# Optimization experiments

Hardware: AMD Instinct MI355X
Metric: run time of the kernel (lower is better)

## Reference

```python
import jax
import jax.numpy as jnp
from jax import lax

D_MODEL = 1024
BATCH = 8
SEQ = 2048
DEPTH = 2

N_MEM = 256
EXPAND = 2
D_INNER = EXPAND * D_MODEL
D_XATTN = D_INNER // 4
XATTN_HEADS = 4
XATTN_HEAD_DIM = D_XATTN // XATTN_HEADS
D_MIX = D_INNER - D_XATTN

MLSTM_HEADS = 4
MLSTM_HEAD_DIM = D_MIX // MLSTM_HEADS
MLSTM_CONV = 4
QKV_BLOCK = 4
N_QKV_BLOCKS = D_MIX // QKV_BLOCK
MLSTM_CHUNK = 64
ML_IN_W = D_MIX + D_XATTN + D_INNER

RWKV_HEAD_DIM = 64
RWKV_HEADS = D_MIX // RWKV_HEAD_DIM
DECAY_RANK = 64
ICLR_RANK = 64
VRES_RANK = 32
GATE_RANK = 128
RW_SHIFT_W = 3 * D_MIX + DECAY_RANK + ICLR_RANK + VRES_RANK + GATE_RANK
RW_IN_W = RW_SHIFT_W + D_XATTN + D_INNER

N_MLSTM = (DEPTH + 1) // 2
N_RWKV = DEPTH // 2

RMS_EPS = 1e-6
MHLN_EPS = 1e-5
RWKV_GN_EPS = 64e-5
L2_EPS = 1e-12


def rms_norm(x, g):
    xf = x.astype(jnp.float32)
    y = xf * lax.rsqrt(jnp.mean(xf * xf, axis=-1, keepdims=True) + RMS_EPS)
    return (y * g.astype(jnp.float32)).astype(x.dtype)


def head_norm(x, n_heads, eps):
    xf = x.astype(jnp.float32).reshape(x.shape[:-1] + (n_heads, -1))
    mu = jnp.mean(xf, axis=-1, keepdims=True)
    var = jnp.mean(jnp.square(xf - mu), axis=-1, keepdims=True)
    return ((xf - mu) * lax.rsqrt(var + eps)).reshape(x.shape)


def causal_dwconv(x, w, b):
    k_w, c = w.shape
    y = lax.conv_general_dilated(x, w[:, None, :].astype(x.dtype), window_strides=(1,),
                                 padding=[(k_w - 1, 0)], dimension_numbers=('NWC', 'WIO', 'NWC'),
                                 feature_group_count=c)
    return y + b.astype(x.dtype)


def blockdiag_linear(x, w):
    xb = x.reshape(x.shape[:-1] + w.shape[:2])
    return jnp.einsum('bsni,nio->bsno', xb, w.astype(x.dtype)).reshape(x.shape)


def token_shift_mix(p, mu):
    prev = jnp.pad(p, ((0, 0), (1, 0), (0, 0)))[:, :-1]
    return p + (prev - p) * mu.astype(p.dtype)


def mlstm_chunkwise(q, k, v, i_pre, logf):
    bsz, nh, seq, dh = q.shape
    n_chunks = seq // MLSTM_CHUNK

    def chunks(t):
        t = t.reshape(t.shape[:2] + (n_chunks, MLSTM_CHUNK) + t.shape[3:])
        return jnp.moveaxis(t, 2, 0)

    causal = jnp.tril(jnp.ones((MLSTM_CHUNK, MLSTM_CHUNK), dtype=bool))

    def step(carry, inp):
        c_st, n_st, m_st = carry
        qb, kb, vb, ib, fb = inp
        b = jnp.cumsum(fb, axis=-1)
        d_mat = jnp.where(causal, b[..., :, None] - b[..., None, :] + ib[..., None, :], -jnp.inf)
        inter = b + m_st[..., None]
        m_t = jnp.maximum(jnp.max(d_mat, axis=-1), inter)
        s = jnp.einsum('bhtd,bhsd->bhts', qb, kb) * jnp.exp(d_mat - m_t[..., None])
        g_in = jnp.exp(inter - m_t)
        num = jnp.einsum('bhts,bhse->bhte', s, vb) + g_in[..., None] * jnp.einsum('bhtd,bhde->bhte', qb, c_st)
        den = jnp.sum(s, axis=-1) + g_in * jnp.einsum('bhtd,bhd->bht', qb, n_st)
        h = num / jnp.maximum(jnp.abs(den), jnp.exp(-m_t))[..., None]
        b_last = b[..., -1]
        w_s = b_last[..., None] - b + ib
        m_new = jnp.maximum(b_last + m_st, jnp.max(w_s, axis=-1))
        kw = kb * jnp.exp(w_s - m_new[..., None])[..., None]
        g_old = jnp.exp(b_last + m_st - m_new)
        c_new = g_old[..., None, None] * c_st + jnp.einsum('bhsd,bhse->bhde', kw, vb)
        n_new = g_old[..., None] * n_st + jnp.sum(kw, axis=2)
        return (c_new, n_new, m_new), h

    init = (jnp.zeros((bsz, nh, dh, dh), jnp.float32), jnp.zeros((bsz, nh, dh), jnp.float32),
            jnp.zeros((bsz, nh), jnp.float32))
    _, hs = lax.scan(step, init, (chunks(q), chunks(k), chunks(v), chunks(i_pre), chunks(logf)))
    return jnp.moveaxis(hs, 0, 2).reshape(bsz, nh, seq, dh)


def mlstm_mixer(u, conv_w, conv_b, wq, wk, wv, w_gate, b_gate, mhn_g, skip):
    bsz, seq, _ = u.shape
    xc = jax.nn.silu(causal_dwconv(u, conv_w, conv_b))
    q = blockdiag_linear(xc, wq)
    k = blockdiag_linear(xc, wk)
    v = blockdiag_linear(u, wv)
    gates = (jnp.concatenate([q, k, v], axis=-1) @ w_gate.astype(u.dtype)).astype(jnp.float32) + b_gate
    i_pre = jnp.moveaxis(gates[..., :MLSTM_HEADS], -1, 1)
    logf = jax.nn.log_sigmoid(jnp.moveaxis(gates[..., MLSTM_HEADS:], -1, 1))

    def heads(t):
        return t.astype(jnp.float32).reshape(bsz, seq, MLSTM_HEADS, MLSTM_HEAD_DIM).transpose(0, 2, 1, 3)

    h = mlstm_chunkwise(heads(q), heads(k) * (MLSTM_HEAD_DIM ** -0.5), heads(v), i_pre, logf)
    h = h.transpose(0, 2, 1, 3).reshape(bsz, seq, D_MIX)
    h = head_norm(h, MLSTM_HEADS, MHLN_EPS) * mhn_g + skip * xc.astype(jnp.float32)
    return h, v


def wkv7_scan(r, w, k, v, a, b):
    bsz, _, nh, n = r.shape

    def step(state, inp):
        r_t, w_t, k_t, v_t, a_t, b_t = inp
        sa = jnp.einsum('bhij,bhj->bhi', state, a_t)
        state = (state * w_t[..., None, :] + sa[..., :, None] * b_t[..., None, :]
                 + v_t[..., :, None] * k_t[..., None, :])
        return state, jnp.einsum('bhij,bhj->bhi', state, r_t)

    s0 = jnp.zeros((bsz, nh, n, n), jnp.float32)
    xs = tuple(jnp.moveaxis(t, 1, 0) for t in (r, w, k, v, a, b))
    _, out = lax.scan(step, s0, xs)
    return jnp.moveaxis(out, 0, 1)


def rwkv7_mixer(p, v_first, w_lora2, w0, a_lora2, a0, v_lora2, v0, g_lora2, k_k, k_a, r_k, lnx_g, lnx_b):
    p = p.astype(jnp.float32)
    bsz, seq, _ = p.shape
    cuts = [D_MIX, 2 * D_MIX, 3 * D_MIX, 3 * D_MIX + DECAY_RANK, 3 * D_MIX + DECAY_RANK + ICLR_RANK,
            3 * D_MIX + DECAY_RANK + ICLR_RANK + VRES_RANK]
    r, k, v, wl, al, vl, gl = jnp.split(p, cuts, axis=-1)
    logw = -jax.nn.softplus(-(w0 + jnp.tanh(wl) @ w_lora2)) - 0.5
    decay = jnp.exp(-jnp.exp(logw))
    a = jax.nn.sigmoid(a0 + al @ a_lora2)
    v = v + (v_first.astype(jnp.float32) - v) * jax.nn.sigmoid(v0 + vl @ v_lora2)
    g = jax.nn.sigmoid(gl) @ g_lora2

    def heads(t):
        return t.reshape(bsz, seq, RWKV_HEADS, RWKV_HEAD_DIM)

    kk = heads(k * k_k)
    kk = kk / jnp.maximum(jnp.sqrt(jnp.sum(kk * kk, axis=-1, keepdims=True)), L2_EPS)
    k = k * (1.0 + (a - 1.0) * k_a)
    rh, kh, vh, ah = heads(r), heads(k), heads(v), heads(a)
    out = wkv7_scan(rh, heads(decay), kh, vh, -kk, kk * ah)
    out = head_norm(out.reshape(bsz, seq, D_MIX), RWKV_HEADS, RWKV_GN_EPS) * lnx_g + lnx_b
    bonus = jnp.sum(rh * kh * r_k, axis=-1, keepdims=True) * vh
    return (out + bonus.reshape(bsz, seq, D_MIX)) * g


def memory_attention(qm, mem_n, w_kv):
    bsz, seq, _ = qm.shape
    km, vm = jnp.split(mem_n @ w_kv.astype(mem_n.dtype), 2, axis=-1)
    q = qm.reshape(bsz, seq, XATTN_HEADS, XATTN_HEAD_DIM)
    km = km.reshape(bsz, -1, XATTN_HEADS, XATTN_HEAD_DIM)
    vm = vm.reshape(bsz, -1, XATTN_HEADS, XATTN_HEAD_DIM)
    s = jnp.einsum('bshd,bmhd->bhsm', q, km).astype(jnp.float32) * (XATTN_HEAD_DIM ** -0.5)
    pr = jax.nn.softmax(s, axis=-1)
    o = jnp.einsum('bhsm,bmhd->bshd', pr, vm.astype(jnp.float32))
    return o.reshape(bsz, seq, D_XATTN)


def setup_inputs(seed: int = 0) -> dict:
    key = jax.random.key(seed)
    ks = iter(jax.random.split(key, 48))
    f32 = jnp.float32

    def nrm(shape, scale):
        return jax.random.normal(next(ks), shape, f32) * scale

    def gain(shape):
        return 1.0 + nrm(shape, 0.02)

    x = nrm((BATCH, SEQ, D_MODEL), 1.0)
    mem = nrm((BATCH, N_MEM, D_MODEL), 1.0)
    norm_g = gain((DEPTH, D_MODEL))
    mem_norm_g = gain((DEPTH, D_MODEL))
    mem_kv_w = nrm((DEPTH, D_MODEL, 2 * D_XATTN), D_MODEL ** -0.5)
    w_out = nrm((DEPTH, D_INNER, D_MODEL), D_INNER ** -0.5)
    ml_w_in = nrm((N_MLSTM, D_MODEL, ML_IN_W), D_MODEL ** -0.5)
    ml_conv_w = nrm((N_MLSTM, MLSTM_CONV, D_MIX), MLSTM_CONV ** -0.5)
    ml_conv_b = nrm((N_MLSTM, D_MIX), 0.01)
    ml_wq = nrm((N_MLSTM, N_QKV_BLOCKS, QKV_BLOCK, QKV_BLOCK), QKV_BLOCK ** -0.5)
    ml_wk = nrm((N_MLSTM, N_QKV_BLOCKS, QKV_BLOCK, QKV_BLOCK), QKV_BLOCK ** -0.5)
    ml_wv = nrm((N_MLSTM, N_QKV_BLOCKS, QKV_BLOCK, QKV_BLOCK), QKV_BLOCK ** -0.5)
    ml_w_gate = nrm((N_MLSTM, 3 * D_MIX, 2 * MLSTM_HEADS), (3 * D_MIX) ** -0.5)
    fgate_bias = jnp.linspace(3.0, 6.0, MLSTM_HEADS, dtype=f32)
    ml_b_gate = jnp.concatenate([nrm((N_MLSTM, MLSTM_HEADS), 0.1),
                                 fgate_bias[None] + nrm((N_MLSTM, MLSTM_HEADS), 0.1)], axis=-1)
    ml_mhn_g = gain((N_MLSTM, D_MIX))
    ml_skip = gain((N_MLSTM, D_MIX))
    rw_w_in = nrm((N_RWKV, D_MODEL, RW_IN_W), D_MODEL ** -0.5)
    rw_mu = jax.random.uniform(next(ks), (N_RWKV, RW_SHIFT_W), f32, 0.0, 1.0)
    rw_w_lora2 = nrm((N_RWKV, DECAY_RANK, D_MIX), 0.5 * DECAY_RANK ** -0.5)
    chan = jnp.linspace(0.0, 1.0, D_MIX, dtype=f32)
    rw_w0 = (-6.5 + 5.0 * chan ** 0.85)[None] + nrm((N_RWKV, D_MIX), 0.1)
    rw_a_lora2 = nrm((N_RWKV, ICLR_RANK, D_MIX), 0.5 * ICLR_RANK ** -0.5)
    rw_a0 = nrm((N_RWKV, D_MIX), 0.1)
    rw_v_lora2 = nrm((N_RWKV, VRES_RANK, D_MIX), 0.5 * VRES_RANK ** -0.5)
    rw_v0 = 1.0 + nrm((N_RWKV, D_MIX), 0.1)
    rw_g_lora2 = nrm((N_RWKV, GATE_RANK, D_MIX), GATE_RANK ** -0.5)
    rw_k_k = 0.85 + nrm((N_RWKV, D_MIX), 0.02)
    rw_k_a = 1.0 + nrm((N_RWKV, D_MIX), 0.02)
    rw_r_k = -0.04 + nrm((N_RWKV, RWKV_HEADS, RWKV_HEAD_DIM), 0.02)
    rw_lnx_g = gain((N_RWKV, D_MIX))
    rw_lnx_b = nrm((N_RWKV, D_MIX), 0.01)
    final_g = gain((D_MODEL,))
    return {'x': x, 'mem': mem, 'norm_g': norm_g, 'mem_norm_g': mem_norm_g, 'mem_kv_w': mem_kv_w,
            'w_out': w_out, 'ml_w_in': ml_w_in, 'ml_conv_w': ml_conv_w, 'ml_conv_b': ml_conv_b,
            'ml_wq': ml_wq, 'ml_wk': ml_wk, 'ml_wv': ml_wv, 'ml_w_gate': ml_w_gate, 'ml_b_gate': ml_b_gate,
            'ml_mhn_g': ml_mhn_g, 'ml_skip': ml_skip, 'rw_w_in': rw_w_in, 'rw_mu': rw_mu,
            'rw_w_lora2': rw_w_lora2, 'rw_w0': rw_w0, 'rw_a_lora2': rw_a_lora2, 'rw_a0': rw_a0,
            'rw_v_lora2': rw_v_lora2, 'rw_v0': rw_v0, 'rw_g_lora2': rw_g_lora2, 'rw_k_k': rw_k_k,
            'rw_k_a': rw_k_a, 'rw_r_k': rw_r_k, 'rw_lnx_g': rw_lnx_g, 'rw_lnx_b': rw_lnx_b,
            'final_g': final_g}


# ... rest of the reference not shown
```

## Files before the change

### kernel.hip

```cpp
#include <hip/hip_runtime.h>
#include <cstdio>
#include <cstdint>

#define LAS __attribute__((address_space(3)))
typedef unsigned short bf16_t;
typedef short bf16x8 __attribute__((ext_vector_type(8)));
typedef short bf16x4 __attribute__((ext_vector_type(4)));
typedef float f32x4 __attribute__((ext_vector_type(4)));
typedef float f32x2 __attribute__((ext_vector_type(2)));
typedef unsigned u32x4 __attribute__((ext_vector_type(4)));
typedef unsigned u32x2 __attribute__((ext_vector_type(2)));

constexpr int NB = 8, SEQ = 2048, DM = 1024, NSEG = 4, SEGT = 512, MS = NB * SEGT;
constexpr int DMIX = 1536, DX = 512, DIN = 2048;
constexpr int ML_W = 4096, RW_SHIFT = 4896, RW_W = 7456;
constexpr int P1W = 5120, P2W = 2560;
constexpr size_t MiB = 1u << 20;
constexpr size_t OFF_WT0 = 0, OFF_WT1 = 8 * MiB, OFF_WO0T = 23 * MiB, OFF_WO1T = 27 * MiB, OFF_WKVT = 31 * MiB  ,
                 OFF_KMEM = 35 * MiB  , OFF_LORAT = 43 * MiB, OFF_MISC = 45 * MiB,
                 OFF_CST = 46 * MiB, OFF_NST = 65 * MiB, OFF_RST = 65 * MiB + 512 * 1024, OFF_H = 69 * MiB, OFF_VF = 77 * MiB,
                 OFF_SEG = 89 * MiB, OFF_MEMN = 248 * MiB;
constexpr size_t OFF_BAR = OFF_MISC, OFF_UTAIL = OFF_MISC + 64 * 1024, OFF_PTAIL = OFF_MISC + 256 * 1024;
constexpr size_t S0_P0 = 0, S0_Q = 32 * MiB, S0_K = 44 * MiB, S0_KT = 56 * MiB, S0_VT = 68 * MiB, S0_XC = 80 * MiB, S0_HRAW = 92 * MiB,
                 S0_YMEM = 116 * MiB, S0_Y = 120 * MiB, S0_GATE = 136 * MiB;
// ... 250 lines not shown
        } else {
            XB_SPIN(xb_ld(&bar[XB_XGEN(b.x)]) == gen, bar);
            __builtin_amdgcn_fence(__ATOMIC_ACQUIRE, "agent");
            asm volatile("s_waitcnt vmcnt(0)" ::: "memory");
        }
    }
    __syncthreads();
}

__device__ __forceinline__ void lds_barrier() { asm volatile("s_waitcnt lgkmcnt(0)" ::: "memory"); __builtin_amdgcn_s_barrier(); asm volatile("" ::: "memory"); }
struct Ctx { int tid, wv, lane, G, bid; LAS unsigned char* lds; unsigned char* seg; };

template <int MODE>
__device__ __forceinline__ void convT_tile(const Ctx& c, const float* src, int ldsrc, int Ksrc, int k0, int n0, bf16_t* dst, int ldd, int koff) {
    LAS float* tile = (LAS float*)c.lds;
    __syncthreads();
#pragma unroll
    for (int rep = 0; rep < 2; ++rep) {
        const int i = (c.tid >> 4) + 32 * rep, j4 = (c.tid & 15) * 4; const int n = n0 + j4; int sc = n;
        if (MODE == 1) sc = (n < RW_SHIFT) ? n : (n < P1W ? -1 : n - (P1W - RW_SHIFT));
        f32x4 v = (f32x4){0.f, 0.f, 0.f, 0.f};
        if (sc >= 0 && (k0 + i) < Ksrc) v = *(const f32x4*)(src + (size_t)(k0 + i) * ldsrc + sc);
        tile[i * 65 + j4 + 0] = v[0]; tile[i * 65 + j4 + 1] = v[1]; tile[i * 65 + j4 + 2] = v[2]; tile[i * 65 + j4 + 3] = v[3];
    }
    __syncthreads();
    { const int j = c.tid >> 3, i8 = (c.tid & 7) * 8;
      if (k0 + i8 < Ksrc) {
        u32x4 w; w.x = pk2(tile[(i8 + 0) * 65 + j], tile[(i8 + 1) * 65 + j]); w.y = pk2(tile[(i8 + 2) * 65 + j], tile[(i8 + 3) * 65 + j]);
        w.z = pk2(tile[(i8 + 4) * 65 + j], tile[(i8 + 5) * 65 + j]); w.w = pk2(tile[(i8 + 6) * 65 + j], tile[(i8 + 7) * 65 + j]);
        *(u32x4*)(dst + (size_t)(n0 + j) * ldd + koff + k0 + i8) = w; } }
}

__device__ __forceinline__ void rms_row_bf16(const float* src, const float* g, bf16_t* dst, int lane) {
    f32x4 v[4]; float ss = 0.f;
#pragma unroll
    for (int i = 0; i < 4; ++i) { v[i] = *(const f32x4*)(src + i * 256 + lane * 4); ss += v[i][0] * v[i][0] + v[i][1] * v[i][1] + v[i][2] * v[i][2] + v[i][3] * v[i][3]; }
    ss = wsum(ss); const float rs = rsqrtf(ss * (1.0f / 1024.0f) + 1e-6f);
#pragma unroll
    for (int i = 0; i < 4; ++i) { const f32x4 gg = *(const f32x4*)(g + i * 256 + lane * 4);
        u32x2 w; w.x = pk2(v[i][0] * rs * gg[0], v[i][1] * rs * gg[1]); w.y = pk2(v[i][2] * rs * gg[2], v[i][3] * rs * gg[3]);
        *(u32x2*)(dst + i * 256 + lane * 4) = w; }
}
__device__ __forceinline__ float add_slabs(const float* src, const bf16_t* slab, int r, int lane, f32x4 (&v)[4]) {
    float ss = 0.f;
#pragma unroll
    for (int i = 0; i < 4; ++i) { v[i] = *(const f32x4*)(src + i * 256 + lane * 4);
#pragma unroll
        for (int ks = 0; ks < 4; ++ks) { const u32x2 t = *(const u32x2*)(slab + ((size_t)ks * MS + r) * DM + i * 256 + lane * 4);
            v[i][0] += bflo(t.x); v[i][1] += bfhi(t.x); v[i][2] += bflo(t.y); v[i][3] += bfhi(t.y); }
        ss += v[i][0] * v[i][0] + v[i][1] * v[i][1] + v[i][2] * v[i][2] + v[i][3] * v[i][3]; }
    return wsum(ss);
}

__device__ __forceinline__ void phase_apre(const P& p, const Ctx& c, int seg) {
    bf16_t* H = (bf16_t*)(p.ws + OFF_H);
    for (int r = c.bid * 8 + c.wv; r < MS; r += c.G * 8) { const int b = r >> 9, tl = r & 511; const size_t grow = (size_t)b * SEQ + seg * SEGT + tl;
        rms_row_bf16(p.x + grow * DM, p.norm_g, H + (size_t)r * DM, c.lane); }
}
__device__ __forceinline__ void phase_a5(const P& p, const Ctx& c, int seg) {
    bf16_t* H = (bf16_t*)(p.ws + OFF_H); const bf16_t* slab = (const bf16_t*)(c.seg + S0_SLAB);
    for (int r = c.bid * 8 + c.wv; r < MS; r += c.G * 8) { const int b = r >> 9, tl = r & 511; const size_t grow = (size_t)b * SEQ + seg * SEGT + tl;
        f32x4 v[4]; const float ss = add_slabs(p.x + grow * DM, slab, r, c.lane, v); const float rs = rsqrtf(ss * (1.0f / 1024.0f) + 1e-6f);
#pragma unroll
        for (int i = 0; i < 4; ++i) { const f32x4 gg = *(const f32x4*)(p.norm_g + DM + i * 256 + c.lane * 4);
            *(f32x4*)(p.out + grow * DM + i * 256 + c.lane * 4) = v[i];
            u32x2 w; w.x = pk2(v[i][0] * rs * gg[0], v[i][1] * rs * gg[1]); w.y = pk2(v[i][2] * rs * gg[2], v[i][3] * rs * gg[3]);
            *(u32x2*)(H + (size_t)r * DM + i * 256 + c.lane * 4) = w; } }
}
__device__ __forceinline__ void phase_b5(const P& p, const Ctx& c, int seg) {
    const bf16_t* slab = (const bf16_t*)(c.seg + S1_SLAB);
    for (int r = c.bid * 8 + c.wv; r < MS; r += c.G * 8) { const int b = r >> 9, tl = r & 511; float* row = p.out + ((size_t)b * SEQ + seg * SEGT + tl) * DM;
        f32x4 v[4]; const float ss = add_slabs(row, slab, r, c.lane, v); const float rs = rsqrtf(ss * (1.0f / 1024.0f) + 1e-6f);
#pragma unroll
        for (int i = 0; i < 4; ++i) { const f32x4 gg = *(const f32x4*)(p.final_g + i * 256 + c.lane * 4); f32x4 o;
            o[0] = v[i][0] * rs * gg[0]; o[1] = v[i][1] * rs * gg[1]; o[2] = v[i][2] * rs * gg[2]; o[3] = v[i][3] * rs * gg[3]; *(f32x4*)(row + i * 256 + c.lane * 4) = o; } }
}

__device__ __forceinline__ void phase0(const P& p, const Ctx& c) {
    const int T0 = 16 * 64, T1 = 16 * 120, T2 = 32 * 16, T3 = 32 * 16, T4 = 16 * 16, T5 = 16 * 16, T6 = 24 * 5;
    const int TT = T0 + T1 + T2 + T3 + T4 + T5 + T6;
    for (int t = c.bid; t < TT; t += c.G) {
        int u = t;
        if (u < T0) { convT_tile<0>(c, p.ml_w_in, ML_W, 1024, (u & 15) * 64, (u >> 4) * 64, (bf16_t*)(p.ws + OFF_WT0), 1024, 0); continue; } u -= T0;
        if (u < T1) { convT_tile<1>(c, p.rw_w_in, RW_W, 1024, (u & 15) * 64, (u >> 4) * 64, (bf16_t*)(p.ws + OFF_WT1), 1024, 0); continue; } u -= T1;
        if (u < T2) { convT_tile<0>(c, p.w_out, DM, 2048, (u & 31) * 64, (u >> 5) * 64, (bf16_t*)(p.ws + OFF_WO0T), 2048, 0); continue; } u -= T2;
        if (u < T3) { convT_tile<0>(c, p.w_out + (size_t)DIN * DM, DM, 2048, (u & 31) * 64, (u >> 5) * 64, (bf16_t*)(p.ws + OFF_WO1T), 2048, 0); continue; } u -= T3;
        if (u < T4) { convT_tile<0>(c, p.mem_kv_w, DM, 1024, (u & 15) * 64, (u >> 4) * 64, (bf16_t*)(p.ws + OFF_WKVT), 1024, 0); continue; } u -= T4;
        if (u < T5) { convT_tile<0>(c, p.mem_kv_w + (size_t)DM * DM, DM, 1024, (u & 15) * 64, (u >> 4) * 64, (bf16_t*)(p.ws + OFF_WKVT + 2 * MiB), 1024, 0); continue; } u -= T5;
        { const int nt = u / 5, j = u % 5; bf16_t* L = (bf16_t*)(p.ws + OFF_LORAT);
          if (j == 0) convT_tile<0>(c, p.rw_w_lora2, DMIX, 64, 0, nt * 64, L, 288, 0);
          else if (j == 1) convT_tile<0>(c, p.rw_a_lora2, DMIX, 64, 0, nt * 64, L, 288, 64);
          else if (j == 2) convT_tile<0>(c, p.rw_v_lora2, DMIX, 32, 0, nt * 64, L, 288, 128);
          else convT_tile<0>(c, p.rw_g_lora2, DMIX, 128, (j - 3) * 64, nt * 64, L, 288, 160); }
    }
    for (int r = c.bid * 8 + c.wv; r < 2 * 2048; r += c.G * 8) { const int l = r >> 11, rr = r & 2047;
        rms_row_bf16(p.mem + (size_t)rr * DM, p.mem_norm_g + l * DM, (bf16_t*)(p.ws + OFF_MEMN) + (size_t)r * DM, c.lane); }
}

struct SchedA0 {
    const unsigned char* ws; unsigned char* seg; int G, c, nextra;
    __device__ __forceinline__ bool next(int i, pg8::Unit& u) const {
        const int L = i * G + c; if (L >= 256 + nextra) return false;
        if (L < 256) { int pm, pn; pg8::remap(L, 16, 16, pm, pn);
            u.A = (const char*)(ws + OFF_H) + (size_t)pm * 256 * 1024 * 2; u.B = (const char*)(ws + OFF_WT0) + (size_t)pn * 256 * 1024 * 2;
            u.O = (char*)(seg + S0_P0) + ((size_t)pm * 256 * ML_W + pn * 256) * 2; u.ldc = ML_W; return true; }
        const int e = L - 256, l = e >> 5, j = e & 31;
        const char* memn = (const char*)(ws + OFF_MEMN) + (size_t)l * 2048 * 1024 * 2; const char* wkv = (const char*)(ws + OFF_WKVT) + (size_t)l * 2 * MiB;
        char* kout = (char*)(ws + OFF_KMEM) + (size_t)l * 4 * MiB;
        if (j < 16) { const int pm = j >> 1, pn = j & 1;
// ... 16 lines not shown
};
struct SchedOut {
    const char* Y; const char* W; char* slab; int G, c;
    __device__ __forceinline__ bool next(int i, pg8::Unit& u) const {
        const int L = i * G + c; if (L >= 256) return false;
        const int ks = L >> 6; int pm, pn; pg8::remap(L & 63, 16, 4, pm, pn);
        u.A = Y + ((size_t)pm * 256 * DIN + ks * 512) * 2; u.B = W + ((size_t)pn * 256 * DIN + ks * 512) * 2;
        u.O = slab + (((size_t)ks * MS + pm * 256) * DM + pn * 256) * 2; u.ldc = DM; return true;
    }
};

__device__ __forceinline__ void phase_a1(const P& p, const Ctx& c, int seg) {
    const bf16_t* P0 = (const bf16_t*)(c.seg + S0_P0);
    bf16_t* Qb = (bf16_t*)(c.seg + S0_Q); bf16_t* Kb = (bf16_t*)(c.seg + S0_K); bf16_t* KT = (bf16_t*)(c.seg + S0_KT); bf16_t* VT = (bf16_t*)(c.seg + S0_VT);
    bf16_t* XC = (bf16_t*)(c.seg + S0_XC); bf16_t* VF = (bf16_t*)(p.ws + OFF_VF);
    float* IPRE = (float*)(c.seg + S0_GATE); float* LOGF = IPRE + 32 * SEGT;
    const bf16_t* UT = (const bf16_t*)(p.ws + OFF_UTAIL);
    LAS float* red = (LAS float*)c.lds;
    LAS bf16_t* kst = (LAS bf16_t*)(c.lds + 98304);
    LAS bf16_t* vst = kst + 1536 * 8;
    const int n = c.tid;
    float wq[4][4], wk[4][4], wv[4][4], G12[4][8], G3[4][8];
    if (n < 384) {
#pragma unroll
        for (int i = 0; i < 4; ++i) { const f32x4 a = *(const f32x4*)(p.ml_wq + n * 16 + i * 4), bb = *(const f32x4*)(p.ml_wk + n * 16 + i * 4), cc = *(const f32x4*)(p.ml_wv + n * 16 + i * 4);
#pragma unroll
            for (int o = 0; o < 4; ++o) { wq[i][o] = a[o]; wk[i][o] = bb[o]; wv[i][o] = cc[o]; } }
#pragma unroll
        for (int i = 0; i < 4; ++i)
#pragma unroll
            for (int g = 0; g < 8; ++g) { G12[i][g] = 0.f; G3[i][g] = 0.f; }
#pragma unroll
        for (int o = 0; o < 4; ++o) {
            const float* gq = p.ml_w_gate + (size_t)(n * 4 + o) * 8; const float* gk = p.ml_w_gate + (size_t)(DMIX + n * 4 + o) * 8; const float* gv = p.ml_w_gate + (size_t)(2 * DMIX + n * 4 + o) * 8;
            const f32x4 q0 = *(const f32x4*)gq, q1 = *(const f32x4*)(gq + 4), k0 = *(const f32x4*)gk, k1 = *(const f32x4*)(gk + 4), v0 = *(const f32x4*)gv, v1 = *(const f32x4*)(gv + 4);
#pragma unroll
            for (int i = 0; i < 4; ++i)
#pragma unroll
                for (int g = 0; g < 4; ++g) { G12[i][g] += wq[i][o] * q0[g] + wk[i][o] * k0[g]; G12[i][g + 4] += wq[i][o] * q1[g] + wk[i][o] * k1[g];
                    G3[i][g] += wv[i][o] * v0[g]; G3[i][g + 4] += wv[i][o] * v1[g]; }
        }
    }
#pragma unroll 1
    for (int it = c.bid; it < MS / 8; it += c.G) {
        const int row0 = it * 8, b = row0 >> 9, tl0 = row0 & 511;
        __syncthreads();
        if (n < 384) {
            float um[3][4];
#pragma unroll
            for (int j = 1; j <= 3; ++j) { u32x2 raw = (u32x2){0u, 0u};
                if (tl0 - j >= 0) raw = *(const u32x2*)(P0 + (unsigned)((row0 - j) * ML_W + n * 4));
                else if (seg > 0) raw = *(const u32x2*)(UT + (unsigned)((b * 3 + (3 - j)) * DMIX + n * 4));
                um[3 - j][0] = bflo(raw.x); um[3 - j][1] = bfhi(raw.x); um[3 - j][2] = bflo(raw.y); um[3 - j][3] = bfhi(raw.y); }
#pragma unroll 1
            for (int tt = 0; tt < 8; ++tt) {
                const unsigned row = (unsigned)(row0 + tt);
                const u32x2 raw = *(const u32x2*)(P0 + (unsigned)(row * ML_W + n * 4));
                float u[4] = {bflo(raw.x), bfhi(raw.x), bflo(raw.y), bfhi(raw.y)}, xc[4], q[4], k[4], v[4];
                { int nn = n; asm volatile("" : "+v"(nn));
                  const f32x4 cb = *(const f32x4*)(p.ml_conv_b + nn * 4), c0 = *(const f32x4*)(p.ml_conv_w + nn * 4), c1 = *(const f32x4*)(p.ml_conv_w + DMIX + nn * 4),
                              c2 = *(const f32x4*)(p.ml_conv_w + 2 * DMIX + nn * 4), c3 = *(const f32x4*)(p.ml_conv_w + 3 * DMIX + nn * 4);
#pragma unroll
                  for (int i = 0; i < 4; ++i) { const float y = cb[i] + c0[i] * um[0][i] + c1[i] * um[1][i] + c2[i] * um[2][i] + c3[i] * u[i]; xc[i] = siluf_(y); } }
                const float ks = 0.05103103630798288f;
#pragma unroll
                for (int o = 0; o < 4; ++o) { q[o] = xc[0] * wq[0][o] + xc[1] * wq[1][o] + xc[2] * wq[2][o] + xc[3] * wq[3][o];
                    k[o] = (xc[0] * wk[0][o] + xc[1] * wk[1][o] + xc[2] * wk[2][o] + xc[3] * wk[3][o]) * ks;
                    v[o] = u[0] * wv[0][o] + u[1] * wv[1][o] + u[2] * wv[2][o] + u[3] * wv[3][o]; }
#pragma unroll
                for (int g = 0; g < 8; ++g) red[(tt * 8 + g) * 384 + n] = xc[0] * G12[0][g] + xc[1] * G12[1][g] + xc[2] * G12[2][g] + xc[3] * G12[3][g] + u[0] * G3[0][g] + u[1] * G3[1][g] + u[2] * G3[2][g] + u[3] * G3[3][g];
                u32x2 w; w.x = pk2(q[0], q[1]); w.y = pk2(q[2], q[3]); *(u32x2*)(Qb + (unsigned)(row * DMIX + n * 4)) = w;
                w.x = pk2(k[0], k[1]); w.y = pk2(k[2], k[3]); *(u32x2*)(Kb + (unsigned)(row * DMIX + n * 4)) = w;
                w.x = pk2(xc[0], xc[1]); w.y = pk2(xc[2], xc[3]); *(u32x2*)(XC + (unsigned)(row * DMIX + n * 4)) = w;
                w.x = pk2(v[0], v[1]); w.y = pk2(v[2], v[3]); *(u32x2*)(VF + (unsigned)(row * DMIX + n * 4)) = w;
#pragma unroll
                for (int o = 0; o < 4; ++o) { kst[(n * 4 + o) * 8 + tt] = f2bf(k[o]); vst[(n * 4 + o) * 8 + tt] = f2bf(v[o]); }
#pragma unroll
                for (int i = 0; i < 4; ++i) { um[0][i] = um[1][i]; um[1][i] = um[2][i]; um[2][i] = u[i]; }
            }
            const int hd = n / 96, dch = (n % 96) * 4;
#pragma unroll
            for (int o = 0; o < 4; ++o) { const unsigned off = (unsigned)(((b * 4 + hd) * 384 + dch + o) * SEGT + tl0);
                *(u32x4*)(KT + off) = *(const LAS u32x4*)(kst + (n * 4 + o) * 8); *(u32x4*)(VT + off) = *(const LAS u32x4*)(vst + (n * 4 + o) * 8); }
        }
        __syncthreads();
        { const int v = c.tid >> 3, part = c.tid & 7; float s = 0.f;
#pragma unroll 8
          for (int i = 0; i < 48; ++i) s += red[v * 384 + part * 48 + i];
          s += __shfl_xor(s, 1); s += __shfl_xor(s, 2); s += __shfl_xor(s, 4);
          if (part == 0) { const int tt = v >> 3, g = v & 7; const float gate = s + p.ml_b_gate[g];
              if (g < 4) IPRE[(b * 4 + g) * SEGT + tl0 + tt] = gate; else LOGF[(b * 4 + g - 4) * SEGT + tl0 + tt] = -softplusf_(-gate); } }
    }
}

__device__ __forceinline__ void attn_item(const P& p, const Ctx& c, int layer, int it, const bf16_t* Qp, int ldq, bf16_t* YM) {
    const int b = it >> 3, head = (it >> 1) & 3, qb = it & 1;
    const bf16_t* Kg = (const bf16_t*)(p.ws + OFF_KMEM + (size_t)layer * 4 * MiB) + (size_t)(b * 256) * 512 + head * 128;
    const bf16_t* Vg = (const bf16_t*)(p.ws + OFF_KMEM + (size_t)layer * 4 * MiB + 2 * MiB) + (size_t)(head * 128) * 2048 + b * 256;
    LAS bf16_t* Ks = (LAS bf16_t*)c.lds;
    LAS bf16_t* Vs = Ks + 256 * 136;
    const int l15 = c.lane & 15, quad = c.lane >> 4;
    __syncthreads();
#pragma unroll
    for (int r = 0; r < 8; ++r) { const int id = c.tid + 512 * r; { const int i = id >> 4, c8 = (id & 15) * 8; *(LAS u32x4*)(Ks + i * 136 + c8) = *(const u32x4*)(Kg + (size_t)i * 512 + c8); }
        { const int i = id >> 5, c8 = (id & 31) * 8; *(LAS u32x4*)(Vs + i * 264 + c8) = *(const u32x4*)(Vg + (size_t)i * 2048 + c8); } }
    __syncthreads();
#pragma unroll 1
    for (int pass = 0; pass < 2; ++pass) {
        const int row0 = b * SEGT + qb * 256 + c.wv * 32 + pass * 16;
        bf16x8 qf[4];
// ... 78 lines not shown
    auto gl_piece = [&](int ch, int pp, int tidv) {
#pragma unroll
        for (int r = 0; r < 2; ++r) { const int id = tidv + 512 * r;
            { const int i = id >> 4, c8 = (id & 15) * 8; const size_t go = ((size_t)b * SEGT + ch * 64 + i) * DMIX + h * 384 + pp * 128 + c8; pq[r] = *(const u32x4*)(Qb + go); pk[r] = *(const u32x4*)(Kb + go); }
            { const int dd = id >> 3, c8 = (id & 7) * 8; pt[r] = *(const u32x4*)(KT + ((size_t)(b * 4 + h) * 384 + pp * 128 + dd) * SEGT + ch * 64 + c8); } } };
    auto gl_chunk = [&](int ch, int tidv) { const int i = tidv >> 3, c8 = (tidv & 7) * 8;
        pvt = *(const u32x4*)(VT + ((size_t)(b * 4 + h) * 384 + sl * 64 + i) * SEGT + ch * 64 + c8);
        if (c.wv == 0) { plf = LOGF[(b * 4 + h) * SEGT + ch * 64 + c.lane]; pip = IPRE[(b * 4 + h) * SEGT + ch * 64 + c.lane]; } };
    { int t0 = c.tid; asm volatile("" : "+v"(t0)); gl_chunk(0, t0); gl_piece(0, 0, t0); }
#pragma unroll 1
    for (int ch = 0; ch < 8; ++ch) {
        const int tl0 = ch * 64; const size_t row0 = (size_t)b * SEGT + tl0;
        int tidv = c.tid, l15 = l15c, quad = quadc;
        asm volatile("" : "+v"(tidv), "+v"(l15), "+v"(quad));
        lds_barrier();
        if (c.wv == 0) {
            float bc = plf;
#pragma unroll
            for (int o = 1; o < 64; o <<= 1) { const float t = __shfl_up(bc, o); if (c.lane >= o) bc += t; }
            const float bl = __shfl(bc, 63);
            bcum[c.lane] = bc; ipr[c.lane] = pip; wgt[c.lane] = __expf(bl - bc + pip); gin[c.lane] = __expf(bc);
            if (c.lane == 0) gtotp[0] = __expf(bl);
        }
#pragma unroll
        for (int j = 0; j < 12; ++j)
#pragma unroll
            for (int jj = 0; jj < 4; ++jj) Cimg[(e16 * 16 + quad * 4 + jj) * 392 + (2 * j + par) * 16 + l15] = f2bf(C[j][jj]);
        lds_barrier();
        { const int i = tidv >> 3, c8 = (tidv & 7) * 8;
          const u32x4 raw = pvt;
          *(LAS u32x4*)(VTs + i * 72 + c8) = raw;
          const f32x4 w0 = *(const LAS f32x4*)(wgt + c8), w1 = *(const LAS f32x4*)(wgt + c8 + 4);
          u32x4 sw; sw.x = pk2(bflo(raw.x) * w0[0], bfhi(raw.x) * w0[1]); sw.y = pk2(bflo(raw.y) * w0[2], bfhi(raw.y) * w0[3]);
          sw.z = pk2(bflo(raw.z) * w1[0], bfhi(raw.z) * w1[1]); sw.w = pk2(bflo(raw.w) * w1[2], bfhi(raw.w) * w1[3]);
          *(LAS u32x4*)(VWs + i * 72 + c8) = sw; }
        if (ch + 1 < 8) gl_chunk(ch + 1, tidv);
        const float gtot = gtotp[0];
#pragma unroll
        for (int j = 0; j < 12; ++j) C[j] *= gtot;
        f32x4 Sa[2], Ia[2]; Sa[0] = Sa[1] = Ia[0] = Ia[1] = (f32x4){0.f, 0.f, 0.f, 0.f};
        float qnacc = 0.f;
#pragma unroll
        for (int pp = 0; pp < 3; ++pp) {
            const int d0 = pp * 128;
            __builtin_amdgcn_sched_barrier(0);
            asm volatile("" : "+v"(tidv));
            lds_barrier();
#pragma unroll
            for (int r = 0; r < 2; ++r) { const int id = tidv + 512 * r;
                { const int i = id >> 4, c8 = (id & 15) * 8; *(LAS u32x4*)(Qs + i * 136 + c8) = pq[r]; *(LAS u32x4*)(Ks + i * 136 + c8) = pk[r]; }
                { const int dd = id >> 3, c8 = (id & 7) * 8; *(LAS u32x4*)(KTs + dd * 72 + c8) = pt[r]; } }
            lds_barrier();
            if (pp < 2) gl_piece(ch, pp + 1, tidv); else if (ch + 1 < 8) gl_piece(ch + 1, 0, tidv);
#pragma unroll
            for (int x = 0; x < 2; ++x) { const int ti = c.wv * 2 + x, tm = ti >> 2, tn = ti & 3;
#pragma unroll
                for (int kk = 0; kk < 4; ++kk) { const bf16x8 a = *(const LAS bf16x8*)(Qs + (tm * 16 + l15) * 136 + kk * 32 + quad * 8);
                    const bf16x8 bk = *(const LAS bf16x8*)(Ks + (tn * 16 + l15) * 136 + kk * 32 + quad * 8);
                    const bf16x8 bc = *(const LAS bf16x8*)(Cimg + (tn * 16 + l15) * 392 + d0 + kk * 32 + quad * 8);
                    Sa[x] = mfma16(a, bk, Sa[x]); Ia[x] = mfma16(a, bc, Ia[x]); } }
#pragma unroll
            for (int jl = 0; jl < 4; ++jl) { const int ntl = 2 * jl + par, j = pp * 4 + jl;
#pragma unroll
                for (int kk = 0; kk < 2; ++kk) { const bf16x8 a = *(const LAS bf16x8*)(VWs + (e16 * 16 + l15) * 72 + kk * 32 + quad * 8);
                    const bf16x8 bb = *(const LAS bf16x8*)(KTs + (ntl * 16 + l15) * 72 + kk * 32 + quad * 8); C[j] = mfma16(a, bb, C[j]); } }
            { const int t = tidv >> 3, part = tidv & 7;
              const u32x4 q0 = *(const LAS u32x4*)(Qs + t * 136 + part * 16), q1 = *(const LAS u32x4*)(Qs + t * 136 + part * 16 + 8);
              const LAS float* np = nold + d0 + part * 16; const f32x4 n0 = *(const LAS f32x4*)np, n1 = *(const LAS f32x4*)(np + 4), n2 = *(const LAS f32x4*)(np + 8), n3 = *(const LAS f32x4*)(np + 12);
              qnacc += bflo(q0.x) * n0[0] + bfhi(q0.x) * n0[1] + bflo(q0.y) * n0[2] + bfhi(q0.y) * n0[3] + bflo(q0.z) * n1[0] + bfhi(q0.z) * n1[1] + bflo(q0.w) * n1[2] + bfhi(q0.w) * n1[3]
                     + bflo(q1.x) * n2[0] + bfhi(q1.x) * n2[1] + bflo(q1.y) * n2[2] + bfhi(q1.y) * n2[3] + bflo(q1.z) * n3[0] + bfhi(q1.z) * n3[1] + bflo(q1.w) * n3[2] + bfhi(q1.w) * n3[3]; }
            { const int dd = tidv >> 2, part = tidv & 3;
              const u32x4 k0 = *(const LAS u32x4*)(KTs + dd * 72 + part * 16), k1 = *(const LAS u32x4*)(KTs + dd * 72 + part * 16 + 8);
              const LAS float* wp = wgt + part * 16; const f32x4 w0 = *(const LAS f32x4*)wp, w1 = *(const LAS f32x4*)(wp + 4), w2 = *(const LAS f32x4*)(wp + 8), w3 = *(const LAS f32x4*)(wp + 12);
              float a = bflo(k0.x) * w0[0] + bfhi(k0.x) * w0[1] + bflo(k0.y) * w0[2] + bfhi(k0.y) * w0[3] + bflo(k0.z) * w1[0] + bfhi(k0.z) * w1[1] + bflo(k0.w) * w1[2] + bfhi(k0.w) * w1[3]
                      + bflo(k1.x) * w2[0] + bfhi(k1.x) * w2[1] + bflo(k1.y) * w2[2] + bfhi(k1.y) * w2[3] + bflo(k1.z) * w3[0] + bfhi(k1.z) * w3[1] + bflo(k1.w) * w3[2] + bfhi(k1.w) * w3[3];
              a = dpp_add<0xB1>(a); a = dpp_add<0x4E>(a);
              if (part == 0) nnew[d0 + dd] = gtot * nold[d0 + dd] + a; }
        }
        qnacc = dpp_add<0xB1>(qnacc); qnacc = dpp_add<0x4E>(qnacc); qnacc = dpp_add<0x141>(qnacc);
        if ((tidv & 7) == 0) qn[tidv >> 3] = qnacc;
#pragma unroll
        for (int x = 0; x < 2; ++x) { const int ti = c.wv * 2 + x, tm = ti >> 2, tn = ti & 3; const int s = tn * 16 + l15; const float bs = bcum[s] - ipr[s];
#pragma unroll
            for (int jj = 0; jj < 4; ++jj) { const int t = tm * 16 + quad * 4 + jj; const float v = (s <= t) ? Sa[x][jj] * __expf(bcum[t] - bs) : 0.f; Sp[t * 72 + s] = f2bf(v); } }
        lds_barrier();
        { const int t = tidv >> 3, part = tidv & 7; const u32x4 sr = *(const LAS u32x4*)(Sp + t * 72 + part * 8);
          float ds = bflo(sr.x) + bfhi(sr.x) + bflo(sr.y) + bfhi(sr.y) + bflo(sr.z) + bfhi(sr.z) + bflo(sr.w) + bfhi(sr.w);
          ds = dpp_add<0xB1>(ds); ds = dpp_add<0x4E>(ds); ds = dpp_add<0x141>(ds);
          if (part == 0) { const float den = ds + gin[t] * qn[t]; rden[t] = 1.0f / fmaxf(fabsf(den), 1.0f); } }
#pragma unroll
        for (int x = 0; x < 2; ++x) { const int ti = c.wv * 2 + x, tm = ti >> 2, tn = ti & 3;
#pragma unroll
            for (int jj = 0; jj < 4; ++jj) Ia[x][jj] *= gin[tm * 16 + quad * 4 + jj];
#pragma unroll
            for (int kk = 0; kk < 2; ++kk) { const bf16x8 a = *(const LAS bf16x8*)(Sp + (tm * 16 + l15) * 72 + kk * 32 + quad * 8);
                const bf16x8 bb = *(const LAS bf16x8*)(VTs + (tn * 16 + l15) * 72 + kk * 32 + quad * 8); Ia[x] = mfma16(a, bb, Ia[x]); } }
        lds_barrier();
#pragma unroll
        for (int x = 0; x < 2; ++x) { const int ti = c.wv * 2 + x, tm = ti >> 2, tn = ti & 3;
#pragma unroll
            for (int jj = 0; jj < 4; ++jj) { const int t = tm * 16 + quad * 4 + jj; HR[(row0 + t) * DMIX + h * 384 + sl * 64 + tn * 16 + l15] = Ia[x][jj] * rden[t]; } }
        if (c.tid < 384) nold[c.tid] = nnew[c.tid];
    }
    lds_barrier();
    if (!save) return;
#pragma unroll
    for (int j = 0; j < 12; ++j)
#pragma unroll
        for (int jj = 0; jj < 4; ++jj) CST[(size_t)(e16 * 16 + quadc * 4 + jj) * 384 + (2 * j + par) * 16 + l15c] = C[j][jj];
    if (c.tid < 384) NST[c.tid] = nold[c.tid];
}

__device__ __forceinline__ void phase_a3(const P& p, const Ctx& c, int seg) {
    const bf16_t* P0 = (const bf16_t*)(c.seg + S0_P0); const float* HR = (const float*)(c.seg + S0_HRAW); const bf16_t* XC = (const bf16_t*)(c.seg + S0_XC);
    const bf16_t* YM = (const bf16_t*)(c.seg + S0_YMEM); bf16_t* Y = (bf16_t*)(c.seg + S0_Y); bf16_t* UT = (bf16_t*)(p.ws + OFF_UTAIL);
#pragma unroll 1
    for (int r = c.bid * 8 + c.wv; r < MS; r += c.G * 8) {
        const int b = r >> 9, tl = r & 511;
// ... 312 lines not shown
        for (int ps = 0; ps < 3; ++ps) {
            const int hh = ps * 8 + (c.lane >> 3), ch = hh * 64 + (c.lane & 7) * 8;
            const f32x4 o0 = *(const f32x4*)(O + (size_t)r * DMIX + ch), o1 = *(const f32x4*)(O + (size_t)r * DMIX + ch + 4);
            float v[8] = {o0[0], o0[1], o0[2], o0[3], o1[0], o1[1], o1[2], o1[3]}; float s = 0.f, s2 = 0.f;
#pragma unroll
            for (int j = 0; j < 8; ++j) { s += v[j]; s2 += v[j] * v[j]; }
            s += __shfl_xor(s, 1); s2 += __shfl_xor(s2, 1); s += __shfl_xor(s, 2); s2 += __shfl_xor(s2, 2); s += __shfl_xor(s, 4); s2 += __shfl_xor(s2, 4);
            const float mean = s * (1.0f / 64.0f), var = fmaxf(s2 * (1.0f / 64.0f) - mean * mean, 0.f), rs = rsqrtf(var + 64e-5f);
            const float rkr = BRKR[((size_t)r * 24 + hh) * 4 + 2];
            const u32x4 vr = *(const u32x4*)(SV + (size_t)r * DMIX + ch), gr = *(const u32x4*)(SG + (size_t)r * DMIX + ch), zr = *(const u32x4*)(P2 + (size_t)r * P2W + 512 + ch);
            const float vv[8] = {bflo(vr.x), bfhi(vr.x), bflo(vr.y), bfhi(vr.y), bflo(vr.z), bfhi(vr.z), bflo(vr.w), bfhi(vr.w)};
            const float gg[8] = {bflo(gr.x), bfhi(gr.x), bflo(gr.y), bfhi(gr.y), bflo(gr.z), bfhi(gr.z), bflo(gr.w), bfhi(gr.w)};
            const float zz[8] = {bflo(zr.x), bfhi(zr.x), bflo(zr.y), bfhi(zr.y), bflo(zr.z), bfhi(zr.z), bflo(zr.w), bfhi(zr.w)};
            float y[8];
#pragma unroll
            for (int j = 0; j < 8; ++j) { const float t = ((v[j] - mean) * rs * p.rw_lnx_g[ch + j] + p.rw_lnx_b[ch + j] + rkr * vv[j]) * gg[j]; y[j] = t * siluf_(zz[j]); }
            *(u32x4*)(Y + (size_t)r * DIN + ch) = (u32x4){pk2(y[0], y[1]), pk2(y[2], y[3]), pk2(y[4], y[5]), pk2(y[6], y[7])};
        }
        { const int cm = c.lane * 8; const u32x4 mr = *(const u32x4*)(YM + (size_t)r * DX + cm), zr = *(const u32x4*)(P2 + (size_t)r * P2W + 512 + DMIX + cm);
          const float mm[8] = {bflo(mr.x), bfhi(mr.x), bflo(mr.y), bfhi(mr.y), bflo(mr.z), bfhi(mr.z), bflo(mr.w), bfhi(mr.w)};
          const float zz[8] = {bflo(zr.x), bfhi(zr.x), bflo(zr.y), bfhi(zr.y), bflo(zr.z), bfhi(zr.z), bflo(zr.w), bfhi(zr.w)};
          float y[8];
#pragma unroll
          for (int j = 0; j < 8; ++j) y[j] = mm[j] * siluf_(zz[j]);
          *(u32x4*)(Y + (size_t)r * DIN + DMIX + cm) = (u32x4){pk2(y[0], y[1]), pk2(y[2], y[3]), pk2(y[4], y[5]), pk2(y[6], y[7])}; }
    }
}

__device__ __forceinline__ bool fresh_ctx(Ctx& c, P& p, unsigned char* ws0) { int t = threadIdx.x; asm volatile("" : "+v"(t)); c.tid = t; c.wv = __builtin_amdgcn_readfirstlane(t >> 6); c.lane = t & 63;
    int bb = (int)blockIdx.x, gg = (int)gridDim.x; asm volatile("" : "+s"(bb), "+s"(gg)); c.bid = bb; c.G = gg;
    size_t z = 0; asm volatile("" : "+s"(z)); p.ws = ws0 + z; c.seg = ws0 + z + OFF_SEG;
    return true; }
__global__ __launch_bounds__(512) void fwd_megakernel(P p_arg) {
    P p = p_arg;
    extern __shared__ __attribute__((aligned(16))) unsigned char shm[];
    LAS unsigned char* lds = (LAS unsigned char*)shm;
    Ctx c; c.tid = threadIdx.x; c.wv = threadIdx.x >> 6; c.lane = threadIdx.x & 63; c.G = gridDim.x; c.bid = blockIdx.x; c.lds = lds; c.seg = p.ws + OFF_SEG;
    volatile LAS unsigned* st = (volatile LAS unsigned*)(lds + LDS_BYTES - 16);
    if (c.tid == 0) { st[0] = 0u; st[1] = 0u; }
    __syncthreads();
    const XcdBarrier xb = xcd_barrier_post((unsigned*)(p.ws + OFF_BAR), st);
#define GSYNC() do { XcdBarrier _xl = xb; size_t _zz = 0; asm volatile("" : "+s"(_zz)); _xl.bar = xb.bar + _zz; _xl.x = xb_xcc_id();     \
        xcd_barrier(_xl); if (RK == 20) { for (int _q = 1; _q < RN; ++_q) xcd_barrier(_xl); } } while (0)
#ifndef RK
#define RK -1
#endif
#ifndef RN
#define RN 1
#endif
#define NREP(k) ((k) == RK ? RN : 1)
#define PH(k) for (int _r = 0; _r < NREP(k); ++_r) if (fresh_ctx(c, p, p_arg.ws))
#define LASTREP(k) (_r + 1 == NREP(k))
    PH(0) phase0(p, c);
    PH(1) phase_apre(p, c, 0);
    GSYNC();
    for (int seg = 0; seg < NSEG; ++seg) {
        PH(2) { SchedA0 S; S.ws = p.ws; S.seg = c.seg; S.G = c.G; S.c = c.bid; S.nextra = (seg == 0) ? 64 : 0;
          pg8::gemm_phase<pg8::EpiBf, SchedA0>(lds, c.tid, 1024, 1024, S, pg8::EpiBf{}); }
        GSYNC();
        PH(3) phase_a1(p, c, seg);
        GSYNC();
        for (int it = c.bid; it < 256; it += c.G) {
            if (it < 192) { PH(4) mlstm_item(p, c, seg, it, LASTREP(4)); }
            else { PH(5) attn_item(p, c, 0, it - 192, (const bf16_t*)(c.seg + S0_P0) + DMIX, ML_W, (bf16_t*)(c.seg + S0_YMEM)); }
        }
        GSYNC();
        PH(6) phase_a3(p, c, seg);
        GSYNC();
        PH(7) { SchedOut S; S.Y = (const char*)(c.seg + S0_Y); S.W = (const char*)(p.ws + OFF_WO0T); S.slab = (char*)(c.seg + S0_SLAB); S.G = c.G; S.c = c.bid;
          pg8::gemm_phase<pg8::EpiBf, SchedOut>(lds, c.tid, DIN, 512, S, pg8::EpiBf{}); }
        GSYNC();
        PH(8) phase_a5(p, c, seg);
        GSYNC();
        PH(9) { SchedB0 S; S.ws = p.ws; S.seg = c.seg; S.G = c.G; S.c = c.bid;
          pg8::gemm_phase<pg8::EpiBf, SchedB0>(lds, c.tid, 1024, 1024, S, pg8::EpiBf{}); }
        GSYNC();
        PH(10) phase_b1(p, c, seg);
        GSYNC();
        for (int it = c.bid; it < 256; it += c.G) {
            if (it < 192) { PH(11) rwkv_chunk_item(p, c, seg, it, LASTREP(11)); }
            else { PH(5) attn_item(p, c, 1, it - 192, (const bf16_t*)(c.seg + S1_P2), P2W, (bf16_t*)(c.seg + S1_YMEM)); }
        }
        GSYNC();
        PH(12) phase_b3(p, c);
        GSYNC();
        PH(13) { SchedOut S; S.Y = (const char*)(c.seg + S1_Y); S.W = (const char*)(p.ws + OFF_WO1T); S.slab = (char*)(c.seg + S1_SLAB); S.G = c.G; S.c = c.bid;
          pg8::gemm_phase<pg8::EpiBf, SchedOut>(lds, c.tid, DIN, 512, S, pg8::EpiBf{}); }
        GSYNC();
        PH(14) phase_b5(p, c, seg);
        PH(1) if (seg + 1 < NSEG) phase_apre(p, c, seg + 1);
        GSYNC();
    }
}

extern "C" void kernel_launch(void* const* d_in, const int* in_sizes, int n_in, void* d_out, int out_size, void* d_ws, size_t ws_size, hipStream_t stream) {
    static int grid = 0;
    if (grid == 0) {
        int dev = 0, cus = 0, per_cu = 0;
        if (hipGetDevice(&dev) != hipSuccess || hipDeviceGetAttribute(&cus, hipDeviceAttributeMultiprocessorCount, dev) != hipSuccess) { grid = -1; return; }
        if (hipFuncSetAttribute((const void*)fwd_megakernel, hipFuncAttributeMaxDynamicSharedMemorySize, LDS_BYTES) != hipSuccess) { fprintf(stderr, "hipFuncSetAttribute failed\n"); grid = -1; return; }
        if (hipOccupancyMaxActiveBlocksPerMultiprocessor(&per_cu, (const void*)fwd_megakernel, 512, LDS_BYTES) != hipSuccess || per_cu < 1) { fprintf(stderr, "occupancy query: %d\n", per_cu); }
        (void)hipGetLastError();
        grid = cus;
        if (n_in != 31 || ws_size < 256 * MiB) { fprintf(stderr, "unexpected n_in %d / ws %zu\n", n_in, ws_size); grid = -1; return; }
    }
    if (grid < 0) return;
    (void)hipMemsetAsync((char*)d_ws + OFF_BAR, 0, XCD_BAR_WORDS * 4, stream);
    P p{};
    const float** f = (const float**)&p;
    for (int i = 0; i < 31; ++i) f[i] = (const float*)d_in[i];
    p.out = (float*)d_out; p.ws = (unsigned char*)d_ws;
    fwd_megakernel<<<dim3(grid), dim3(512), LDS_BYTES, stream>>>(p);
}
```

Before: 2.280 ms.

## Overlap next-segment RMSNorm with attention items and reorder mLSTM item schedule

When the grid has 256 workgroups, the next segment's input RMSNorm moves into the memory-attention workgroups of the RWKV phase. This removes one grid-wide barrier per segment and the separate pre-norm pass. The mLSTM/attention work items are remapped so neighbouring blocks take related chunks. The mLSTM conv loop now prefetches the next row's input one iteration ahead. The chunk MFMA loops are reordered to reuse the Q and V fragments across tiles, cutting LDS reads. The overlap depends on the RWKV phase not reading x for the next segment, and it only applies when the grid size is exactly 256.

Measured after the change: 2.247 ms. Within noise of the previous version (-1.4%).

```diff
diff --git a/kernel.hip b/kernel.hip
--- a/kernel.hip
+++ b/kernel.hip
@@ -326,9 +326,9 @@
     return wsum(ss);
 }
 
-__device__ __forceinline__ void phase_apre(const P& p, const Ctx& c, int seg) {
+__device__ __forceinline__ void phase_apre(const P& p, const Ctx& c, int seg, int wg, int nwg) {
     bf16_t* H = (bf16_t*)(p.ws + OFF_H);
-    for (int r = c.bid * 8 + c.wv; r < MS; r += c.G * 8) { const int b = r >> 9, tl = r & 511; const size_t grow = (size_t)b * SEQ + seg * SEGT + tl;
+    for (int r = wg * 8 + c.wv; r < MS; r += nwg * 8) { const int b = r >> 9, tl = r & 511; const size_t grow = (size_t)b * SEQ + seg * SEGT + tl;
         rms_row_bf16(p.x + grow * DM, p.norm_g, H + (size_t)r * DM, c.lane); }
 }
 __device__ __forceinline__ void phase_a5(const P& p, const Ctx& c, int seg) {
@@ -451,10 +451,12 @@
                 if (tl0 - j >= 0) raw = *(const u32x2*)(P0 + (unsigned)((row0 - j) * ML_W + n * 4));
                 else if (seg > 0) raw = *(const u32x2*)(UT + (unsigned)((b * 3 + (3 - j)) * DMIX + n * 4));
                 um[3 - j][0] = bflo(raw.x); um[3 - j][1] = bfhi(raw.x); um[3 - j][2] = bflo(raw.y); um[3 - j][3] = bfhi(raw.y); }
+            u32x2 nraw = *(const u32x2*)(P0 + (unsigned)(row0 * ML_W + n * 4));
 #pragma unroll 1
             for (int tt = 0; tt < 8; ++tt) {
                 const unsigned row = (unsigned)(row0 + tt);
-                const u32x2 raw = *(const u32x2*)(P0 + (unsigned)(row * ML_W + n * 4));
+                const u32x2 raw = nraw;
+                if (tt + 1 < 8) nraw = *(const u32x2*)(P0 + (unsigned)((row + 1) * ML_W + n * 4));
                 float u[4] = {bflo(raw.x), bfhi(raw.x), bflo(raw.y), bfhi(raw.y)}, xc[4], q[4], k[4], v[4];
                 { int nn = n; asm volatile("" : "+v"(nn));
                   const f32x4 cb = *(const f32x4*)(p.ml_conv_b + nn * 4), c0 = *(const f32x4*)(p.ml_conv_w + nn * 4), c1 = *(const f32x4*)(p.ml_conv_w + DMIX + nn * 4),
@@ -639,18 +641,19 @@
                 { const int dd = id >> 3, c8 = (id & 7) * 8; *(LAS u32x4*)(KTs + dd * 72 + c8) = pt[r]; } }
             lds_barrier();
             if (pp < 2) gl_piece(ch, pp + 1, tidv); else if (ch + 1 < 8) gl_piece(ch + 1, 0, tidv);
-#pragma unroll
-            for (int x = 0; x < 2; ++x) { const int ti = c.wv * 2 + x, tm = ti >> 2, tn = ti & 3;
-#pragma unroll
-                for (int kk = 0; kk < 4; ++kk) { const bf16x8 a = *(const LAS bf16x8*)(Qs + (tm * 16 + l15) * 136 + kk * 32 + quad * 8);
-                    const bf16x8 bk = *(const LAS bf16x8*)(Ks + (tn * 16 + l15) * 136 + kk * 32 + quad * 8);
-                    const bf16x8 bc = *(const LAS bf16x8*)(Cimg + (tn * 16 + l15) * 392 + d0 + kk * 32 + quad * 8);
-                    Sa[x] = mfma16(a, bk, Sa[x]); Ia[x] = mfma16(a, bc, Ia[x]); } }
-#pragma unroll
-            for (int jl = 0; jl < 4; ++jl) { const int ntl = 2 * jl + par, j = pp * 4 + jl;
-#pragma unroll
-                for (int kk = 0; kk < 2; ++kk) { const bf16x8 a = *(const LAS bf16x8*)(VWs + (e16 * 16 + l15) * 72 + kk * 32 + quad * 8);
-                    const bf16x8 bb = *(const LAS bf16x8*)(KTs + (ntl * 16 + l15) * 72 + kk * 32 + quad * 8); C[j] = mfma16(a, bb, C[j]); } }
+            { const int tm = c.wv >> 1, tn0 = (c.wv & 1) * 2;
+#pragma unroll
+              for (int kk = 0; kk < 4; ++kk) { const bf16x8 a = *(const LAS bf16x8*)(Qs + (tm * 16 + l15) * 136 + kk * 32 + quad * 8);
+#pragma unroll
+                  for (int x = 0; x < 2; ++x) { const int tn = tn0 + x;
+                      const bf16x8 bk = *(const LAS bf16x8*)(Ks + (tn * 16 + l15) * 136 + kk * 32 + quad * 8);
+                      const bf16x8 bc = *(const LAS bf16x8*)(Cimg + (tn * 16 + l15) * 392 + d0 + kk * 32 + quad * 8);
+                      Sa[x] = mfma16(a, bk, Sa[x]); Ia[x] = mfma16(a, bc, Ia[x]); } } }
+            { const bf16x8 va0 = *(const LAS bf16x8*)(VWs + (e16 * 16 + l15) * 72 + quad * 8), va1 = *(const LAS bf16x8*)(VWs + (e16 * 16 + l15) * 72 + 32 + quad * 8);
+#pragma unroll
+              for (int jl = 0; jl < 4; ++jl) { const int ntl = 2 * jl + par, j = pp * 4 + jl;
+                  C[j] = mfma16(va0, *(const LAS bf16x8*)(KTs + (ntl * 16 + l15) * 72 + quad * 8), C[j]);
+                  C[j] = mfma16(va1, *(const LAS bf16x8*)(KTs + (ntl * 16 + l15) * 72 + 32 + quad * 8), C[j]); } }
             { const int t = tidv >> 3, part = tidv & 7;
               const u32x4 q0 = *(const LAS u32x4*)(Qs + t * 136 + part * 16), q1 = *(const LAS u32x4*)(Qs + t * 136 + part * 16 + 8);
               const LAS float* np = nold + d0 + part * 16; const f32x4 n0 = *(const LAS f32x4*)np, n1 = *(const LAS f32x4*)(np + 4), n2 = *(const LAS f32x4*)(np + 8), n3 = *(const LAS f32x4*)(np + 12);
@@ -1069,7 +1072,7 @@
 #define PH(k) for (int _r = 0; _r < NREP(k); ++_r) if (fresh_ctx(c, p, p_arg.ws))
 #define LASTREP(k) (_r + 1 == NREP(k))
     PH(0) phase0(p, c);
-    PH(1) phase_apre(p, c, 0);
+    PH(1) phase_apre(p, c, 0, c.bid, c.G);
     GSYNC();
     for (int seg = 0; seg < NSEG; ++seg) {
         PH(2) { SchedA0 S; S.ws = p.ws; S.seg = c.seg; S.G = c.G; S.c = c.bid; S.nextra = (seg == 0) ? 64 : 0;
@@ -1077,7 +1080,8 @@
         GSYNC();
         PH(3) phase_a1(p, c, seg);
         GSYNC();
-        for (int it = c.bid; it < 256; it += c.G) {
+        for (int it0 = c.bid; it0 < 256; it0 += c.G) {
+            const int xq = it0 & 7, yq = it0 >> 3; const int it = (yq < 24) ? ((xq * 4 + yq / 6) * 6 + yq % 6) : (192 + (yq - 24) * 8 + xq);
             if (it < 192) { PH(4) mlstm_item(p, c, seg, it, LASTREP(4)); }
             else { PH(5) attn_item(p, c, 0, it - 192, (const bf16_t*)(c.seg + S0_P0) + DMIX, ML_W, (bf16_t*)(c.seg + S0_YMEM)); }
         }
@@ -1096,7 +1100,8 @@
         GSYNC();
         for (int it = c.bid; it < 256; it += c.G) {
             if (it < 192) { PH(11) rwkv_chunk_item(p, c, seg, it, LASTREP(11)); }
-            else { PH(5) attn_item(p, c, 1, it - 192, (const bf16_t*)(c.seg + S1_P2), P2W, (bf16_t*)(c.seg + S1_YMEM)); }
+            else { PH(5) attn_item(p, c, 1, it - 192, (const bf16_t*)(c.seg + S1_P2), P2W, (bf16_t*)(c.seg + S1_YMEM));
+                   if (c.G == 256) { PH(1) if (seg + 1 < NSEG) phase_apre(p, c, seg + 1, it - 192, 64); } }
         }
         GSYNC();
         PH(12) phase_b3(p, c);
@@ -1105,8 +1110,7 @@
           pg8::gemm_phase<pg8::EpiBf, SchedOut>(lds, c.tid, DIN, 512, S, pg8::EpiBf{}); }
         GSYNC();
         PH(14) phase_b5(p, c, seg);
-        PH(1) if (seg + 1 < NSEG) phase_apre(p, c, seg + 1);
-        GSYNC();
+        if (c.G != 256) { PH(1) if (seg + 1 < NSEG) phase_apre(p, c, seg + 1, c.bid, c.G); GSYNC(); }
     }
 }
 
```
